# Optimization experiments

Hardware: AMD Instinct MI355X
Metric: run time of the kernel (lower is better)

The kernel has to match this reference:

```python
import jax, jax.numpy as jnp
from jax import lax


D_MODEL = 1024
BATCH = 4
SEQ = 8192
DEPTH = 4
DEC_BATCH = 2
DEC_SEQ = 16384

N_MEM = 256
XA_HEADS = 4
XA_HEAD_DIM = 128
XA_WIDTH = XA_HEADS * XA_HEAD_DIM
CHUNK = 128
SGU_WIDTH = 1536
SGU_GROUPS = 8
SGU_GROUP_DIM = SGU_WIDTH // SGU_GROUPS
MLA_HEADS = 8
Q_LORA = 256
KV_LORA = 128
QK_NOPE = 128
QK_ROPE = 64
V_HEAD = 128
ROPE_THETA = 10000.0
Q_BLOCK = 128
D_FF = 2816
N_SGU_LAYERS = (DEPTH + 1) // 2
N_MLA_LAYERS = DEPTH // 2
NORM_EPS = 1e-6


def rms_norm(x, g):
    xf = x.astype(jnp.float32)
    y = xf * lax.rsqrt(jnp.mean(xf * xf, axis=-1, keepdims=True) + NORM_EPS)
    return (y * g.astype(jnp.float32)).astype(x.dtype)


def swiglu(h, w_in, w_out):
    gu = h @ w_in
    g, u = gu[..., :D_FF], gu[..., D_FF:]
    return (jax.nn.silu(g) * u) @ w_out


def rope_tables(seq_len):
    inv_freq = 1.0 / (ROPE_THETA ** (jnp.arange(0, QK_ROPE, 2, dtype=jnp.float32) / QK_ROPE))
    ang = jnp.arange(seq_len, dtype=jnp.float32)[:, None] * inv_freq[None, :]
    return jnp.cos(ang), jnp.sin(ang)


def apply_rope(x, cos, sin):
    half = x.shape[-1] // 2
    x1, x2 = x[..., :half], x[..., half:]
    c = cos.astype(x.dtype)
    s = sin.astype(x.dtype)
    return jnp.concatenate([x1 * c - x2 * s, x1 * s + x2 * c], axis=-1)


def memory_kv(mem, g, w):
    b, m, _ = mem.shape
    kv = rms_norm(mem, g) @ w
    k, v = kv[..., :XA_WIDTH], kv[..., XA_WIDTH:]
    return (k.reshape(b, m, XA_HEADS, XA_HEAD_DIM), v.reshape(b, m, XA_HEADS, XA_HEAD_DIM))


def memory_attention(q, mem_k, mem_v):
    b, s, _ = q.shape
    q = q.reshape(b, s, XA_HEADS, XA_HEAD_DIM) * (XA_HEAD_DIM ** -0.5)
    sc = jnp.einsum('bshd,bmhd->bhsm', q, mem_k, preferred_element_type=jnp.float32)
    p = jax.nn.softmax(sc, axis=-1).astype(mem_v.dtype)
    o = jnp.einsum('bhsm,bmhd->bshd', p, mem_v)
    return o.reshape(b, s, XA_WIDTH)


def sgu_mixer(h, mem_k, mem_v, w_in, v_norm, w_s, b_s, w_out):
    b, s, _ = h.shape
    proj = h @ w_in
    uv = jax.nn.gelu(proj[..., :2 * SGU_WIDTH])
    u, v = uv[..., :SGU_WIDTH], uv[..., SGU_WIDTH:]
    v = rms_norm(v, v_norm).reshape(b, s // CHUNK, CHUNK, SGU_GROUPS, SGU_GROUP_DIM)
    mixed = jnp.einsum('gpq,bnqgc->bnpgc', w_s, v) + b_s.T[None, None, :, :, None]
    gated = u * mixed.reshape(b, s, SGU_WIDTH)
    xa = memory_attention(proj[..., 2 * SGU_WIDTH:], mem_k, mem_v)
    return jnp.concatenate([gated, xa], axis=-1) @ w_out


def mla_mixer(h, mem_k, mem_v, cos, sin, w_in, q_norm, w_uq, kv_norm, w_uk, w_uv, w_out):
    b, s, _ = h.shape
    o1 = Q_LORA
    o2 = o1 + KV_LORA
    o3 = o2 + QK_ROPE
    proj = h @ w_in
    c_q = rms_norm(proj[..., :o1], q_norm)
    c_kv = rms_norm(proj[..., o1:o2], kv_norm)
    k_rope = apply_rope(proj[..., o2:o3], cos, sin)
    q = (c_q @ w_uq).reshape(b, s, MLA_HEADS, QK_NOPE + QK_ROPE)
    q_rope = apply_rope(q[..., QK_NOPE:], cos[:, None, :], sin[:, None, :])
    q_lat = jnp.einsum('bshn,chn->bshc', q[..., :QK_NOPE], w_uk)
    q_full = jnp.concatenate([q_lat, q_rope], axis=-1) * ((QK_NOPE + QK_ROPE) ** -0.5)
    k_full = jnp.concatenate([c_kv, k_rope], axis=-1)
    dk = KV_LORA + QK_ROPE
    q_blocks = q_full.reshape(b, s // Q_BLOCK, Q_BLOCK, MLA_HEADS, dk).transpose(1, 0, 2, 3, 4)

    def attend(qb):
        sc = jnp.einsum('bqhd,bkd->bhqk', qb, k_full, preferred_element_type=jnp.float32)
        p = jax.nn.softmax(sc, axis=-1).astype(c_kv.dtype)
        return jnp.einsum('bhqk,bkc->bqhc', p, c_kv)

    o_lat = lax.map(attend, q_blocks).transpose(1, 0, 2, 3, 4).reshape(b, s, MLA_HEADS, KV_LORA)
    o = jnp.einsum('bshc,chv->bshv', o_lat, w_uv).reshape(b, s, MLA_HEADS * V_HEAD)
    xa = memory_attention(proj[..., o3:], mem_k, mem_v)
    return jnp.concatenate([o, xa], axis=-1) @ w_out


def trunk(x, mem, p):
    cos, sin = rope_tables(x.shape[1])
    for i in range(DEPTH):
        j = i // 2
        x = x + 0.5 * swiglu(rms_norm(x, p['ffn1_norm'][i]), p['ffn1_w_in'][i], p['ffn1_w_out'][i])
        mem_k, mem_v = memory_kv(mem, p['mem_norm'][i], p['w_mem_kv'][i])
        h = rms_norm(x, p['mix_norm'][i])
        if i % 2 == 0:
            x = x + sgu_mixer(h, mem_k, mem_v, p['sgu_w_in'][j], p['sgu_v_norm'][j],
                              p['sgu_w_s'][j], p['sgu_b_s'][j], p['sgu_w_out'][j])
        else:
            x = x + mla_mixer(h, mem_k, mem_v, cos, sin, p['mla_w_in'][j], p['mla_q_norm'][j],
                              p['mla_w_uq'][j], p['mla_kv_norm'][j], p['mla_w_uk'][j],
                              p['mla_w_uv'][j], p['mla_w_out'][j])
        x = x + 0.5 * swiglu(rms_norm(x, p['ffn2_norm'][i]), p['ffn2_w_in'][i], p['ffn2_w_out'][i])
    return rms_norm(x, p['final_norm'])


def setup_inputs(seed: int = 0) -> dict:
    key = jax.random.key(seed)
    ks = jax.random.split(key, 32)

    def nrm(k, shape, scale):
        return jax.random.normal(k, shape, jnp.float32) * scale

    def gain(k, shape):
        return 1.0 + 0.02 * jax.random.normal(k, shape, jnp.float32)

    sgu_in = 2 * SGU_WIDTH + XA_WIDTH
    mla_in = Q_LORA + KV_LORA + QK_ROPE + XA_WIDTH
    return {
        'x_prompt': nrm(ks[0], (BATCH, SEQ, D_MODEL), 1.0),
        'x_sample': nrm(ks[1], (DEC_BATCH, DEC_SEQ, D_MODEL), 1.0),
        'mem_prompt': nrm(ks[2], (BATCH, N_MEM, D_MODEL), 1.0),
        'mem_sample': nrm(ks[3], (DEC_BATCH, N_MEM, D_MODEL), 1.0),
        'ffn1_norm': gain(ks[4], (DEPTH, D_MODEL)),
        'ffn1_w_in': nrm(ks[5], (DEPTH, D_MODEL, 2 * D_FF), D_MODEL ** -0.5),
        'ffn1_w_out': nrm(ks[6], (DEPTH, D_FF, D_MODEL), D_FF ** -0.5),
        'mix_norm': gain(ks[7], (DEPTH, D_MODEL)),
        'mem_norm': gain(ks[8], (DEPTH, D_MODEL)),
        'w_mem_kv': nrm(ks[9], (DEPTH, D_MODEL, 2 * XA_WIDTH), D_MODEL ** -0.5),
        'ffn2_norm': gain(ks[10], (DEPTH, D_MODEL)),
        'ffn2_w_in': nrm(ks[11], (DEPTH, D_MODEL, 2 * D_FF), D_MODEL ** -0.5),
        'ffn2_w_out': nrm(ks[12], (DEPTH, D_FF, D_MODEL), D_FF ** -0.5),
        'sgu_w_in': nrm(ks[13], (N_SGU_LAYERS, D_MODEL, sgu_in), D_MODEL ** -0.5),
        'sgu_v_norm': gain(ks[14], (N_SGU_LAYERS, SGU_WIDTH)),
        'sgu_w_s': nrm(ks[15], (N_SGU_LAYERS, SGU_GROUPS, CHUNK, CHUNK), 0.5 * CHUNK ** -0.5),
        'sgu_b_s': 1.0 + nrm(ks[16], (N_SGU_LAYERS, SGU_GROUPS, CHUNK), 0.02),
        'sgu_w_out': nrm(ks[17], (N_SGU_LAYERS, SGU_WIDTH + XA_WIDTH, D_MODEL), (SGU_WIDTH + XA_WIDTH) ** -0.5),
        'mla_w_in': nrm(ks[18], (N_MLA_LAYERS, D_MODEL, mla_in), D_MODEL ** -0.5),
        'mla_q_norm': gain(ks[19], (N_MLA_LAYERS, Q_LORA)),
        'mla_w_uq': nrm(ks[20], (N_MLA_LAYERS, Q_LORA, MLA_HEADS * (QK_NOPE + QK_ROPE)), Q_LORA ** -0.5),
        'mla_kv_norm': gain(ks[21], (N_MLA_LAYERS, KV_LORA)),
        'mla_w_uk': nrm(ks[22], (N_MLA_LAYERS, KV_LORA, MLA_HEADS, QK_NOPE), KV_LORA ** -0.5),
        'mla_w_uv': nrm(ks[23], (N_MLA_LAYERS, KV_LORA, MLA_HEADS, V_HEAD), KV_LORA ** -0.5),
        'mla_w_out': nrm(ks[24], (N_MLA_LAYERS, MLA_HEADS * V_HEAD + XA_WIDTH, D_MODEL), (MLA_HEADS * V_HEAD + XA_WIDTH) ** -0.5),
        'final_norm': gain(ks[25], (D_MODEL,)),
    }


def reference(x_prompt, x_sample, mem_prompt, mem_sample, ffn1_norm, ffn1_w_in, ffn1_w_out,
              mix_norm, mem_norm, w_mem_kv, ffn2_norm, ffn2_w_in, ffn2_w_out,
              sgu_w_in, sgu_v_norm, sgu_w_s, sgu_b_s, sgu_w_out,
              mla_w_in, mla_q_norm, mla_w_uq, mla_kv_norm, mla_w_uk, mla_w_uv, mla_w_out,
              final_norm):
    p = {
        'ffn1_norm': ffn1_norm, 'ffn1_w_in': ffn1_w_in, 'ffn1_w_out': ffn1_w_out,
        'mix_norm': mix_norm, 'mem_norm': mem_norm, 'w_mem_kv': w_mem_kv,
        'ffn2_norm': ffn2_norm, 'ffn2_w_in': ffn2_w_in, 'ffn2_w_out': ffn2_w_out,
        'sgu_w_in': sgu_w_in, 'sgu_v_norm': sgu_v_norm, 'sgu_w_s': sgu_w_s,
        'sgu_b_s': sgu_b_s, 'sgu_w_out': sgu_w_out,
        'mla_w_in': mla_w_in, 'mla_q_norm': mla_q_norm, 'mla_w_uq': mla_w_uq,
        'mla_kv_norm': mla_kv_norm, 'mla_w_uk': mla_w_uk, 'mla_w_uv': mla_w_uv,
        'mla_w_out': mla_w_out, 'final_norm': final_norm,
    }
    y_prompt = trunk(x_prompt, mem_prompt, p)
    y_sample = trunk(x_sample, mem_sample, p)
    return (y_prompt, y_sample)
```

## Files before the change

### kernel.hip

```cpp
#include <hip/hip_runtime.h>
#include <hip/hip_cooperative_groups.h>
#include <cstdio>
#include <cstdint>
namespace cg = cooperative_groups;

#define LAS __attribute__((address_space(3)))
typedef unsigned short bf16_t;
typedef short bf16x8 __attribute__((ext_vector_type(8)));
typedef short s16x4 __attribute__((ext_vector_type(4)));
typedef float f32x4 __attribute__((ext_vector_type(4)));
typedef float f32x16 __attribute__((ext_vector_type(16)));
typedef unsigned u32x2 __attribute__((ext_vector_type(2)));
typedef unsigned u32x4 __attribute__((ext_vector_type(4)));

constexpr int NTOK = 65536, TPROMPT = 32768, DM = 1024, DFF = 2816;
constexpr int NCU = 256, NTHR = 512;
constexpr float EPS = 1e-6f;
#ifndef XLO
#define XLO 0
#endif
constexpr int XLD = 2048;
constexpr int HID_LD = 2816, P_LD = 2048, C2_LD = 2048, QF_LD = 1536, K_LD = 192;
constexpr int LDS_STAGE = 131072, LDS_TOTAL = 163840, LDS_ST = 131072, LDS_TAB = 159488;

// ... 516 lines not shown
        RESC(alB); __syncthreads();
        SBAR(); qkt<MLA>(pA0, pA1, K_lds, KR_lds, qr, ql, r32, hi);
        finishSM(pB0, pB1, alB, l_reg, pa0, pa1, pa2, pa3); SBAR();
        if (SD == 1 || j + 3 < NT) SLOAD(SE, (j + 1 + SD) * 64); SBAR();
        pv_d0(o, vb0 + SHM_V, pa0, pa1, pa2, pa3); partialSM<MLA>(pA0, pA1, m_reg, mnA, alA);
        __syncthreads(); SWAIT(); SWRITE(1, SO);
        RESC(alA); __syncthreads();
    }
    SBAR(); qkt<MLA>(pB0, pB1, K_lds + SHM_K, KR_lds + SHM_KR, qr, ql, r32, hi);
    finishSM(pA0, pA1, alA, l_reg, pa0, pa1, pa2, pa3); SBAR();
    pv_d0(o, vb0, pa0, pa1, pa2, pa3); partialSM<MLA>(pB0, pB1, m_reg, mnB, alB);
    __syncthreads(); RESC(alB);
    finishSM(pB0, pB1, alB, l_reg, pa0, pa1, pa2, pa3); SBAR();
    pv_d0(o, vb0 + SHM_V, pa0, pa1, pa2, pa3);
    if (hi == 0) li_l[r32] = l_reg; asm volatile("s_waitcnt lgkmcnt(0)" ::: "memory");
    float rli[16];
#pragma unroll
    for (int r = 0; r < 16; ++r) rli[r] = __builtin_amdgcn_rcpf(li_l[crow(r, hi)]);
    if (do_store) {
#pragma unroll
        for (int r = 0; r < 16; ++r) { const int orow = crow(r, hi);
#pragma unroll
            for (int d0 = 0; d0 < 4; ++d0) gst<bf16_t>(Ow + (size_t)orow * ldo + d0 * 32 + r32, f2bf(o[d0][r] * rli[r])); }
    }
    __syncthreads();
#undef SLOAD
#undef SWRITE
#undef SWAIT
#undef RESC
}


constexpr int TB3 = 40960, AL3_WS = 3 * TB3;
static_assert(AL3_WS + 2048 <= LDS_ST, "DMA attention ring overflows into the statistics");
__device__ __forceinline__ void qkt12(f32x16& p0, f32x16& p1, const char* Ks, const char* KRs, const bf16x8* qr, int r32, int hi) {
    p0 = f32x16{}; p1 = f32x16{};
#pragma unroll
    for (int d0 = 0; d0 < 8; ++d0) { const int cb = (d0 * 16 + hi * 8) * 2;
        const bf16x8 b0 = *reinterpret_cast<const bf16x8*>(Ks + KSWZ(r32, cb));
        const bf16x8 b1 = *reinterpret_cast<const bf16x8*>(Ks + KSWZ(32 + r32, cb));
        p0 = __builtin_amdgcn_mfma_f32_32x32x16_bf16(b0, qr[d0], p0, 0, 0, 0);
        p1 = __builtin_amdgcn_mfma_f32_32x32x16_bf16(b1, qr[d0], p1, 0, 0, 0); }
#pragma unroll
    for (int d0 = 0; d0 < 4; ++d0) { const int cb = (d0 * 16 + hi * 8) * 2;
        const bf16x8 b0 = *reinterpret_cast<const bf16x8*>(KRs + KRSWZ(r32, cb));
        const bf16x8 b1 = *reinterpret_cast<const bf16x8*>(KRs + KRSWZ(32 + r32, cb));
        p0 = __builtin_amdgcn_mfma_f32_32x32x16_bf16(b0, qr[8 + d0], p0, 0, 0, 0);
        p1 = __builtin_amdgcn_mfma_f32_32x32x16_bf16(b1, qr[8 + d0], p1, 0, 0, 0); }
}
template <bool MLA, int ldq, int ldk, int ldo>
__device__ __forceinline__ void attn_dma(const bf16_t* __restrict__ Qw, const bf16_t* __restrict__ Kg, const bf16_t* __restrict__ Vg, int seq, bf16_t* __restrict__ Ow, bool do_store, char* lds, const int tid) {
    constexpr int RB = ldk * 2, NQ = MLA ? 12 : 8;
    const int wid = __builtin_amdgcn_readfirstlane(tid >> 6), lane = tid & 63, r32 = lane & 31, hi = lane >> 5;
    float* ws = (float*)(lds + AL3_WS) + wid * 64; float* li_l = ws; float* al_l = ws + 32;
    float m_reg = -1e30f, l_reg = 0; f32x16 o[4] = {}; bf16x8 qr[NQ];
    const bf16_t* Ql = Qw + (size_t)r32 * ldq + hi * 8;
#pragma unroll
    for (int d0 = 0; d0 < NQ; ++d0) qr[d0] = gld<bf16x8>(Ql + d0 * 16);
    unsigned voffK, voffV, voffR;
    { const int G = wid * 64 + lane, row = G >> 4, sl = G & 15; voffK = (unsigned)(row * RB + ((sl ^ (row & 15)) * 16)); }
    { const int G = wid * 64 + lane, sub = G >> 5, r = G & 31, kk = (sub >> 2) * 8 + (r >> 2), k = (kk & ~0xC) | ((kk & 4) << 1) | ((kk & 8) >> 1), c = (sub & 3) * 32 + (r & 3) * 8;
      voffV = (unsigned)(k * RB + c * 2); }
    { const int G = wid * 64 + lane, row = G >> 3, sl = G & 7; voffR = (unsigned)(row * RB + 256 + ((sl ^ ((row >> 1) & 7)) * 16)); }
    const int vrd = v_rd_base(lane);
    LAS unsigned char* ldsl = (LAS unsigned char*)lds;
#define DMA3(boff, t) do { const char* _tb = (const char*)Kg + (size_t)(t) * (64 * RB); const char* _tv = MLA ? _tb : (const char*)Vg + (size_t)(t) * (64 * RB); LAS unsigned char* _lb = ldsl + (boff) + wid * 1024; \
        __builtin_amdgcn_global_load_lds((const unsigned*)(_tb + voffK), (LAS unsigned*)(_lb), 16, 0, 0); \
        __builtin_amdgcn_global_load_lds((const unsigned*)(_tb + 32 * RB + voffK), (LAS unsigned*)(_lb + 8192), 16, 0, 0); \
        __builtin_amdgcn_global_load_lds((const unsigned*)(_tv + voffV), (LAS unsigned*)(_lb + 16384), 16, 0, 0); \
        __builtin_amdgcn_global_load_lds((const unsigned*)(_tv + 32 * RB + voffV), (LAS unsigned*)(_lb + 24576), 16, 0, 0); \
        if constexpr (MLA) __builtin_amdgcn_global_load_lds((const unsigned*)(_tb + voffR), (LAS unsigned*)(_lb + 32768), 16, 0, 0); } while (0)
#define QKT3(P0, P1, boff) do { if constexpr (MLA) qkt12(P0, P1, lds + (boff), lds + (boff) + 32768, qr, r32, hi); else qkt<false>(P0, P1, lds + (boff), nullptr, qr, nullptr, r32, hi); } while (0)
#define RESC3(a) do { if (__any((a) < 1.f)) { if (hi == 0) al_l[r32] = (a); asm volatile("s_waitcnt lgkmcnt(0)" ::: "memory"); \
    _Pragma("unroll") for (int d = 0; d < 4; ++d) _Pragma("unroll") for (int r = 0; r < 16; ++r) o[d][r] *= al_l[crow(r, hi)]; } } while (0)
#define VB3(boff) ((int)(uintptr_t)(lds + (boff) + 16384) + vrd)
    f32x16 pA0, pA1, pB0, pB1; float mnA, mnB, alA, alB; bf16x8 pa0, pa1, pa2, pa3; const int NT = seq / 64;
    int bp = 0, bc = TB3, bn = 2 * TB3;
    DMA3(0, 0); DMA3(TB3, 1);
    asm volatile("s_waitcnt vmcnt(0)" ::: "memory"); __syncthreads();
    QKT3(pA0, pA1, 0); partialSM<MLA>(pA0, pA1, m_reg, mnA, alA);
    for (int j = 1; j + 1 < NT; j += 2) {
        DMA3(bn, j + 1);
        QKT3(pB0, pB1, bc);
        finishSM(pA0, pA1, alA, l_reg, pa0, pa1, pa2, pa3);
        pv_d0(o, VB3(bp), pa0, pa1, pa2, pa3); partialSM<MLA>(pB0, pB1, m_reg, mnB, alB);
        asm volatile("s_waitcnt vmcnt(0)" ::: "memory"); __syncthreads();
        RESC3(alB);
        { const int t_ = bp; bp = bc; bc = bn; bn = t_; }
        if (j + 2 < NT) DMA3(bn, j + 2);
        QKT3(pA0, pA1, bc);
        finishSM(pB0, pB1, alB, l_reg, pa0, pa1, pa2, pa3);
        pv_d0(o, VB3(bp), pa0, pa1, pa2, pa3); partialSM<MLA>(pA0, pA1, m_reg, mnA, alA);
        asm volatile("s_waitcnt vmcnt(0)" ::: "memory"); __syncthreads();
        RESC3(alA);
        { const int t_ = bp; bp = bc; bc = bn; bn = t_; }
    }
    SBAR(); QKT3(pB0, pB1, bc);
    finishSM(pA0, pA1, alA, l_reg, pa0, pa1, pa2, pa3); SBAR();
    pv_d0(o, VB3(bp), pa0, pa1, pa2, pa3); partialSM<MLA>(pB0, pB1, m_reg, mnB, alB);
    RESC3(alB);
    finishSM(pB0, pB1, alB, l_reg, pa0, pa1, pa2, pa3); SBAR();
    pv_d0(o, VB3(bc), pa0, pa1, pa2, pa3);
    if (hi == 0) li_l[r32] = l_reg; asm volatile("s_waitcnt lgkmcnt(0)" ::: "memory");
    float rli[16];
#pragma unroll
    for (int r = 0; r < 16; ++r) rli[r] = __builtin_amdgcn_rcpf(li_l[crow(r, hi)]);
    if (do_store) {
#pragma unroll
    for (int r = 0; r < 16; ++r) { const int orow = crow(r, hi);
#pragma unroll
        for (int d0 = 0; d0 < 4; ++d0) gst<bf16_t>(Ow + (size_t)orow * ldo + d0 * 32 + r32, f2bf(o[d0][r] * rli[r])); }
    }
    __syncthreads();
#undef QKT3
#undef DMA3
#undef RESC3
#undef VB3
}

enum { MAP_PLAIN = 0, MAP_FFN_IN, MAP_SGU_IN, MAP_MLA_IN };
__device__ __forceinline__ int map_col(int mode, int n0) {
    if (mode == MAP_FFN_IN) { const int pn = n0 >> 8, w = n0 & 255; return (w >> 7) * DFF + pn * 128 + (w & 127); }
    if (mode == MAP_SGU_IN) { return n0 < 1536 ? n0 : (n0 < 2048 ? 3072 + (n0 - 1536) : 1536 + (n0 - 2048)); }
    if (mode == MAP_MLA_IN) { return n0 < 448 ? n0 : (n0 < 512 ? -1 : 448 + (n0 - 512)); }
    return n0;
}
__device__ __forceinline__ int cvtT(const float* __restrict__ src, int sld, int K, int N, bf16_t* __restrict__ dst, const float* __restrict__ gain, float scale, int mode, float* tile, const int tid, int& tnext, int tbase) {
    const int ntk = K / 64, ntn = N / 256, tx = tid & 63, ty = tid >> 6;
    for (; tnext < tbase + ntk * ntn; tnext += NCU) {
        const int t = tnext - tbase, nb = t / ntk, kb = t % ntk; const int sc = map_col(mode, nb * 256 + (tx >> 4) * 64);
        __syncthreads();
        f32x4 v[8];
#pragma unroll
        for (int ps = 0; ps < 8; ++ps) { v[ps] = (f32x4){0.f, 0.f, 0.f, 0.f}; if (sc >= 0) v[ps] = gld<f32x4>(src + (size_t)(kb * 64 + ps * 8 + ty) * sld + sc + (tx & 15) * 4); }
#pragma unroll
        for (int ps = 0; ps < 8; ++ps) { const int kk = ps * 8 + ty; const float g = gain ? gld<float>(gain + kb * 64 + kk) * scale : scale; *(f32x4*)(tile + kk * 260 + tx * 4) = v[ps] * g; }
        __syncthreads();
#pragma unroll
        for (int q = 0; q < 4; ++q) {
            const int item = q * 512 + tid, n = item & 255, k8 = (item >> 8) * 8;
            u32x4 w;
            w[0] = cvtpk(tile[(k8 + 0) * 260 + n], tile[(k8 + 1) * 260 + n]); w[1] = cvtpk(tile[(k8 + 2) * 260 + n], tile[(k8 + 3) * 260 + n]);
            w[2] = cvtpk(tile[(k8 + 4) * 260 + n], tile[(k8 + 5) * 260 + n]); w[3] = cvtpk(tile[(k8 + 6) * 260 + n], tile[(k8 + 7) * 260 + n]);
            gst<u32x4>(dst + (size_t)(nb * 256 + n) * K + kb * 64 + k8, w);
        }
    }
    return tbase + ntk * ntn;
}

enum { OP_PREP = 0, OP_GSYNC, OP_G_MEMKV, OP_G_FFN1, OP_G_FFN2, OP_G_SGU_IN, OP_MIX, OP_MEMATT, OP_G_SGU_OUT, OP_G_MLA_IN, OP_KVPOST, OP_G_MLA_Q, OP_MLA_ATT, OP_G_MLA_OUT, OP_FINAL };
#define PC(op, l, sub) (unsigned char)((op) | ((l) << 4) | ((sub) << 6))
#define SGU_LAYER(l) PC(OP_G_FFN1, l, 0), PC(OP_G_FFN2, l, 0), PC(OP_G_SGU_IN, l, 0), PC(OP_MIX, l, 0), PC(OP_MEMATT, l, 0), PC(OP_G_SGU_OUT, l, 0), PC(OP_G_FFN1, l, 1), PC(OP_G_FFN2, l, 1)
#define MLA_LAYER(l) PC(OP_G_FFN1, l, 0), PC(OP_G_FFN2, l, 0), PC(OP_G_MLA_IN, l, 0), PC(OP_KVPOST, l, 0), PC(OP_G_MLA_Q, l, 0), PC(OP_GSYNC, l, 0), PC(OP_MLA_ATT, l, 0), PC(OP_MEMATT, l, 0), PC(OP_G_MLA_OUT, l, 0), PC(OP_G_FFN1, l, 1), PC(OP_G_FFN2, l, 1)
constexpr int NPROG = 46;
__constant__ unsigned char PROG[NPROG] = {
    PC(OP_PREP, 0, 0), PC(OP_GSYNC, 0, 0), PC(OP_G_MEMKV, 0, 0), PC(OP_GSYNC, 0, 0),
    SGU_LAYER(0), MLA_LAYER(1),
    PC(OP_GSYNC, 0, 0), PC(OP_PREP, 2, 0), PC(OP_GSYNC, 0, 0),
    SGU_LAYER(2), MLA_LAYER(3),
    PC(OP_FINAL, 0, 0) };

__global__ __launch_bounds__(512, 2) void fwd_megakernel(Params p) {
    extern __shared__ __attribute__((aligned(16))) unsigned char shm[];
    cg::grid_group grid = cg::this_grid();
    const int cu = blockIdx.x;
    LAS unsigned char* lds = (LAS unsigned char*)shm;
    float* st = (float*)(shm + LDS_ST);
    float* st_rsx = st, *st_rv = st + 256, *st_rq = st + 512, *st_xacc = st + 1024, *st_vacc = st + 2048, *st_qacc = st + 3072;
    float* tile = (float*)shm;
    const float** tab = (const float**)(shm + LDS_TAB);
    if (threadIdx.x < 26) tab[threadIdx.x] = p.in[threadIdx.x];
    __syncthreads();
#define PIN(i) as_global(((const float* volatile*)tab)[i])
    grid.sync();
    int nsync = 0;
    for (int pc = 0; pc < NPROG; ++pc) {
        int tid = threadIdx.x; asm volatile("" : "+v"(tid));
        const int wid = tid >> 6, lane = tid & 63;
        unsigned char* ws = p.ws; float* outp = p.out; asm volatile("" : "+s"(ws), "+s"(outp)); ws = as_global(ws); outp = as_global(outp);
        bf16_t* X = (bf16_t*)outp;
        unsigned char* slab = ws + WS_SCR + (size_t)cu * SLAB;
        bf16_t* HID = (bf16_t*)(slab + SCR_HID);
        bf16_t* Pb = (bf16_t*)(slab + SCR_P);
        bf16_t* VT = (bf16_t*)(slab + SCR_VT);
        bf16_t* QF = (bf16_t*)(slab + SCR_QF);
        bf16_t* C2 = (bf16_t*)(slab + SCR_C2);
        bf16_t* KB = (bf16_t*)(ws + WS_KBUF);
        bf16_t* MEMKV = (bf16_t*)(ws + WS_MEMKV);
        float* kvraw = (float*)(C2 + 256);
        const float* rcos = (const float*)(ws + WS_ROPE); const float* rsin = rcos + 16384 * 32;
        const size_t hstepTok = (size_t)TPROMPT * 2;
        const size_t hstepLoc = (size_t)128 * 2;

#ifdef RUN_UNTIL
        if (pc >= RUN_UNTIL && pc != NPROG - 1) continue;
#endif
        const int code = PROG[pc], op = code & 15, l = (code >> 4) & 3, sub = (code >> 6) & 1, dup = code >> 7, j = l >> 1;
        unsigned char* slot = ws + ((l & 1) ? WS_SLOTB : WS_SLOTA);
        const bool is_gemm = (op == OP_G_MEMKV || op == OP_G_FFN1 || op == OP_G_FFN2 || op == OP_G_SGU_IN || op == OP_G_SGU_OUT || op == OP_G_MLA_IN || op == OP_G_MLA_Q || op == OP_G_MLA_OUT);
        if (is_gemm) {
            GemmArgs g{}; Epi e{}; e.cu = cu; e.ws = ws; e.out = outp; e.st = st; e.alpha = 1.f; bool run = true;
            if (op == OP_G_MEMKV) {
                run = cu < 96; const int ll = cu / 24, rem = cu % 24, rb = rem >> 2, pn = rem & 3;
                g.A = (const bf16_t*)(ws + WS_MEMN) + (size_t)rb * 256 * 1024; g.hstepA = (size_t)128 * 1024 * 2; g.lda = 1024;
                g.Bt = (const bf16_t*)(ws + WS_MEMW) + ((size_t)ll * 1024 + pn * 256) * 1024; g.K = 1024; g.nN = 1;
                e.mode = EP_MEMKV;
            } else if (op == OP_G_FFN1) {
                g.A = X + (size_t)cu * 128 * XLD; g.hstepA = hstepTok * XLD; g.lda = XLD; g.Bt = (const bf16_t*)(slot + (sub == 0 ? SL_F1I : SL_F2I)); g.K = 1024; g.nN = 22;
                e.mode = EP_FFN1;
            } else if (op == OP_G_FFN2) {
                g.A = HID; g.hstepA = hstepLoc * HID_LD; g.lda = HID_LD; g.Bt = (const bf16_t*)(slot + (sub == 0 ? SL_F1O : SL_F2O)); g.K = 2816; g.nN = 4;
                e.mode = EP_XUPD; e.alpha = dup ? 0.f : 0.5f;
            } else if (op == OP_G_SGU_IN) {
                g.A = X + (size_t)cu * 128 * XLD; g.hstepA = hstepTok * XLD; g.lda = XLD; g.Bt = (const bf16_t*)(slot + SG_IN); g.K = 1024; g.nN = 14;
                e.mode = EP_SGU_IN;
                if (tid < 256) { st_vacc[tid] = 0.f; st_vacc[256 + tid] = 0.f; st_vacc[512 + tid] = 0.f; st_vacc[768 + tid] = 0.f; }
            } else if (op == OP_G_SGU_OUT) {
                g.A = Pb; g.hstepA = hstepLoc * P_LD; g.lda = P_LD; g.Bt = (const bf16_t*)(slot + SG_OUT); g.K = 2048; g.nN = 4;
                e.mode = EP_XUPD; e.alpha = 1.0f;
            } else if (op == OP_G_MLA_IN) {
                g.A = X + (size_t)cu * 128 * XLD; g.hstepA = hstepTok * XLD; g.lda = XLD; g.Bt = (const bf16_t*)(slot + ML_IN); g.K = 1024; g.nN = 4;
                e.mode = EP_MLA_IN;
                if (tid < 256) { st_qacc[tid] = 0.f; st_qacc[256 + tid] = 0.f; st_qacc[512 + tid] = 0.f; st_qacc[768 + tid] = 0.f; }
            } else if (op == OP_G_MLA_Q) {
                g.A = C2; g.hstepA = hstepLoc * C2_LD; g.lda = C2_LD; g.Bt = (const bf16_t*)(slot + ML_Q); g.K = 256; g.nN = 6;
                e.mode = EP_MLA_Q;
            } else {
                g.A = C2; g.hstepA = hstepLoc * C2_LD; g.lda = C2_LD; g.Bt = (const bf16_t*)(slot + ML_OUT); g.K = 1536; g.nN = 4;
                e.mode = EP_XUPD; e.alpha = 1.0f;
            }
            __syncthreads();
            if (run) gemm_phase(lds, g, e, tid);
            if (tid < 256) {
                if (e.mode == EP_XUPD) { st_rsx[tid] = rsqrtf(((st_xacc[tid] + st_xacc[256 + tid]) + (st_xacc[512 + tid] + st_xacc[768 + tid])) * (1.f / 1024.f) + EPS); st_xacc[tid] = 0.f; st_xacc[256 + tid] = 0.f; st_xacc[512 + tid] = 0.f; st_xacc[768 + tid] = 0.f; }
                else if (e.mode == EP_SGU_IN) st_rv[tid] = rsqrtf(((st_vacc[tid] + st_vacc[256 + tid]) + (st_vacc[512 + tid] + st_vacc[768 + tid])) * (1.f / 1536.f) + EPS);
                else if (e.mode == EP_MLA_IN) st_rq[tid] = rsqrtf(((st_qacc[tid] + st_qacc[256 + tid]) + (st_qacc[512 + tid] + st_qacc[768 + tid])) * (1.f / 256.f) + EPS);
            }
            __syncthreads();
        } else if (op == OP_GSYNC) {
            __builtin_amdgcn_fence(__ATOMIC_RELEASE, "agent"); asm volatile("s_waitcnt vmcnt(0) lgkmcnt(0)" ::: "memory");
            __syncthreads();
            ++nsync;
            if (tid == 0) {
                unsigned* bar = (unsigned*)(ws + WS_BAR);
                __hip_atomic_fetch_add(bar, 1u, __ATOMIC_RELAXED, __HIP_MEMORY_SCOPE_AGENT);
                while (__hip_atomic_load(bar, __ATOMIC_RELAXED, __HIP_MEMORY_SCOPE_AGENT) < (unsigned)(NCU * nsync)) __builtin_amdgcn_s_sleep(4);
            }
            __syncthreads();
            __builtin_amdgcn_fence(__ATOMIC_ACQUIRE, "agent"); asm volatile("s_waitcnt vmcnt(0) lgkmcnt(0)" ::: "memory");
            __syncthreads();
        } else if (op == OP_PREP) {
            const int nitems = (l == 0) ? 16 : 12; int tnext = cu, tbase = 0;
            for (int item = 0; item < nitems; ++item) {
                const float* src; int sld, K, N, mode = MAP_PLAIN; bf16_t* dst; const float* gain = nullptr; bool skip = false;
                if (item < 12) {
                    const int ll = l + item / 6, m = item % 6; unsigned char* sl = ws + ((ll & 1) ? WS_SLOTB : WS_SLOTA); const int jj = ll >> 1;
                    if (m == 0 || m == 2) { src = PIN(m == 0 ? 5 : 11) + (size_t)ll * 1024 * 5632; sld = 5632; K = 1024; N = 5632; dst = (bf16_t*)(sl + (m == 0 ? SL_F1I : SL_F2I)); gain = PIN(m == 0 ? 4 : 10) + ll * 1024; mode = MAP_FFN_IN; }
                    else if (m == 1 || m == 3) { src = PIN(m == 1 ? 6 : 12) + (size_t)ll * 2816 * 1024; sld = 1024; K = 2816; N = 1024; dst = (bf16_t*)(sl + (m == 1 ? SL_F1O : SL_F2O)); }
                    else if (m == 4) {
                        if ((ll & 1) == 0) { src = PIN(13) + (size_t)jj * 1024 * 3584; sld = 3584; K = 1024; N = 3584; dst = (bf16_t*)(sl + SG_IN); gain = PIN(7) + ll * 1024; mode = MAP_SGU_IN; }
                        else { src = PIN(18) + (size_t)jj * 1024 * 960; sld = 960; K = 1024; N = 1024; dst = (bf16_t*)(sl + ML_IN); gain = PIN(7) + ll * 1024; mode = MAP_MLA_IN; }
                    } else {
                        if ((ll & 1) == 0) { src = PIN(17) + (size_t)jj * 2048 * 1024; sld = 1024; K = 2048; N = 1024; dst = (bf16_t*)(sl + SG_OUT); }
                        else { skip = true; src = nullptr; sld = K = N = 64; dst = nullptr; }
                    }
                } else { const int ll = item - 12; src = PIN(9) + (size_t)ll * 1024 * 1024; sld = 1024; K = 1024; N = 1024; dst = (bf16_t*)(ws + WS_MEMW) + (size_t)ll * 1024 * 1024; gain = PIN(8) + ll * 1024; }
                if (!skip) tbase = cvtT(src, sld, K, N, dst, gain, 1.f, mode, tile, tid, tnext, tbase);
            }
            __syncthreads();
            const size_t gt = (size_t)cu * NTHR + tid, gn = (size_t)NCU * NTHR;
            {
                const int jj = l >> 1; const float* wsp = PIN(15) + (size_t)jj * 8 * 128 * 128; bf16_t* d = (bf16_t*)(ws + WS_SLOTA + SG_WS);
                for (size_t i = gt; i < (size_t)8 * 128 * 128; i += gn) d[i] = f2bf(wsp[i]);
            }
            {
                const int jj = l >> 1; unsigned char* sl = ws + WS_SLOTB;
                const float* wuq = PIN(20) + (size_t)jj * 256 * 1536; const float* wuk = PIN(22) + (size_t)jj * 128 * 8 * 128; const float* qn = PIN(19) + jj * 256;
                bf16_t* dq = (bf16_t*)(sl + ML_Q); const float qs = 0.07216878364870322f;
                for (size_t i = gt; i < (size_t)1536 * 256; i += gn) {
                    const int n = (int)(i >> 8), k = (int)(i & 255); float v;
                    if (n < 1024) { const int h = n >> 7, c = n & 127; const float* a = wuq + (size_t)k * 1536 + h * 192; const float* b = wuk + ((size_t)c * 8 + h) * 128; float sacc = 0.f;
                        for (int d = 0; d < 128; d += 4) { const f32x4 x = *(const f32x4*)(a + d), y = *(const f32x4*)(b + d); sacc += x[0] * y[0] + x[1] * y[1] + x[2] * y[2] + x[3] * y[3]; } v = sacc; }
                    else { const int rem = n - 1024, t = rem >> 8, w = rem & 255, half = w >> 7, hh = (w & 127) >> 5, j2 = w & 31; v = wuq[(size_t)k * 1536 + (4 * t + hh) * 192 + 128 + 32 * half + j2]; }
                    dq[i] = f2bf(v * qn[k] * qs);
                }
                const float* wuv = PIN(23) + (size_t)jj * 128 * 8 * 128; const float* wo = PIN(24) + (size_t)jj * 1536 * 1024; bf16_t* dout = (bf16_t*)(sl + ML_OUT);
                for (size_t i = gt; i < (size_t)8 * 64 * 256; i += gn) {
                    const int n = (int)(i & 255) * 4, c = (int)((i >> 8) & 63) * 2, h = (int)(i >> 14);
                    const float* a0 = wuv + ((size_t)c * 8 + h) * 128; const float* a1 = a0 + 8 * 128; const float* b = wo + (size_t)(h * 128) * 1024 + n;
                    f32x4 s0 = {0.f, 0.f, 0.f, 0.f}, s1 = {0.f, 0.f, 0.f, 0.f};
#pragma unroll 8
                    for (int d = 0; d < 128; ++d) { const f32x4 bv = *(const f32x4*)(b + (size_t)d * 1024); s0 += bv * a0[d]; s1 += bv * a1[d]; }
                    const int kk = h * 128 + c;
#pragma unroll
                    for (int q = 0; q < 4; ++q) *(unsigned*)(dout + (size_t)(n + q) * 1536 + kk) = cvtpk(s0[q], s1[q]);
                }
                for (size_t i = gt; i < (size_t)512 * 256; i += gn) {
                    const int kk = 1024 + (int)(i >> 8), n = (int)(i & 255) * 4; const f32x4 v = *(const f32x4*)(wo + (size_t)kk * 1024 + n);
#pragma unroll
                    for (int q = 0; q < 4; ++q) dout[(size_t)(n + q) * 1536 + kk] = f2bf(v[q]);
                }
            }
            if (l == 0) {
                {
                    bf16_t* memn = (bf16_t*)(ws + WS_MEMN);
                    for (int r = cu * 8 + wid; r < 1536; r += NCU * 8) {
                        const float* src = r < 1024 ? PIN(2) + (size_t)r * 1024 : PIN(3) + (size_t)(r - 1024) * 1024;
                        f32x4 v[4]; float ss = 0.f;
#pragma unroll
                        for (int q = 0; q < 4; ++q) { v[q] = *(const f32x4*)(src + q * 256 + lane * 4); ss += v[q][0] * v[q][0] + v[q][1] * v[q][1] + v[q][2] * v[q][2] + v[q][3] * v[q][3]; }
                        ss = wave_sum(ss); const float rs = rsqrtf(ss * (1.f / 1024.f) + EPS);
#pragma unroll
                        for (int q = 0; q < 4; ++q) { u32x2 w; w[0] = cvtpk(v[q][0] * rs, v[q][1] * rs); w[1] = cvtpk(v[q][2] * rs, v[q][3] * rs); *(u32x2*)(memn + (size_t)r * 1024 + q * 256 + lane * 4) = w; }
                    }
                }
                {
                    float* c = (float*)(ws + WS_ROPE); float* s = c + 16384 * 32;
                    for (int i = cu * NTHR + tid; i < 16384 * 32; i += NCU * NTHR) {
                        const int pos = i >> 5, jj = i & 31;
                        double bp = 1.0; for (int t = 0; t < jj; ++t) bp *= 1.333521432163324;
                        const float invf = 1.0f / (float)bp;
                        const float ang = (float)pos * invf;
                        const double ad = (double)ang, kq = rint(ad * 0.6366197723675814);
                        const double r = (ad - kq * 1.5707963267948966) - kq * 6.123233995736766e-17, r2 = r * r;
                        const double sr = r * (1.0 + r2 * (-1.0 / 6 + r2 * (1.0 / 120 + r2 * (-1.0 / 5040 + r2 * (1.0 / 362880 + r2 * (-1.0 / 39916800 + r2 * (1.0 / 6227020800.0)))))));
                        const double cr = 1.0 + r2 * (-0.5 + r2 * (1.0 / 24 + r2 * (-1.0 / 720 + r2 * (1.0 / 40320 + r2 * (-1.0 / 3628800 + r2 * (1.0 / 479001600.0 + r2 * (-1.0 / 87178291200.0)))))));
                        const int qd = ((int)kq) & 3;
                        const double sd = (qd == 0) ? sr : (qd == 1) ? cr : (qd == 2) ? -sr : -cr;
                        const double cd = (qd == 0) ? cr : (qd == 1) ? -sr : (qd == 2) ? -cr : sr;
                        c[i] = (float)cd; s[i] = (float)sd;
                    }
                }
                {
                    const float* xin0 = PIN(0); const float* xin1 = PIN(1);
                    for (int it = 0; it < 8; ++it) {
                        f32x4 v[4][4];
#pragma unroll
                        for (int u = 0; u < 4; ++u) { const int rr = wid + 8 * (4 * it + u), ai = rr >> 7, pr = rr & 127; const float* src = (ai ? xin1 : xin0) + ((size_t)cu * 128 + pr) * 1024;
#pragma unroll
                            for (int q = 0; q < 4; ++q) v[u][q] = gld<f32x4>(src + q * 256 + lane * 4); }
#pragma unroll
                        for (int u = 0; u < 4; ++u) { const int rr = wid + 8 * (4 * it + u), ai = rr >> 7, pr = rr & 127;
                            bf16_t* dst = X + ((size_t)ai * TPROMPT + (size_t)cu * 128 + pr) * XLD; float ss = 0.f;
#pragma unroll
                            for (int q = 0; q < 4; ++q) ss += v[u][q][0] * v[u][q][0] + v[u][q][1] * v[u][q][1] + v[u][q][2] * v[u][q][2] + v[u][q][3] * v[u][q][3];
                            ss = wave_sum(ss);
#pragma unroll
                            for (int q = 0; q < 4; ++q) {
                                u32x2 h, lo; h[0] = cvtpk(v[u][q][0], v[u][q][1]); h[1] = cvtpk(v[u][q][2], v[u][q][3]);
                                gst<u32x2>(dst + q * 256 + lane * 4, h);
                                if (XLO) { lo[0] = cvtpk(v[u][q][0] - bflo(h[0]), v[u][q][1] - bfhi(h[0])); lo[1] = cvtpk(v[u][q][2] - bflo(h[1]), v[u][q][3] - bfhi(h[1])); gst<u32x2>(dst + 1024 + q * 256 + lane * 4, lo); }
                            }
                            if (lane == 0) st_rsx[rr] = rsqrtf(ss * (1.f / 1024.f) + EPS);
                        }
                    }
                    if (tid < 256) { st_xacc[tid] = 0.f; st_xacc[256 + tid] = 0.f; st_xacc[512 + tid] = 0.f; st_xacc[768 + tid] = 0.f; }
                }
            }
        } else if (op == OP_MIX) {
#ifndef NO_MIX
            const int gi = wid, fr = lane & 15, fq = lane >> 4;
            const bf16_t* Wsg = (const bf16_t*)(slot + SG_WS) + (size_t)gi * 128 * 128;
            const float* vgain = PIN(14) + j * 1536 + gi * 192; const float* bs = PIN(16) + (size_t)j * 8 * 128 + gi * 128;
            for (int ai = 0; ai < 2; ++ai) {
                float rvq[4][8];
#pragma unroll
                for (int ks = 0; ks < 4; ++ks)
#pragma unroll
                    for (int i = 0; i < 8; ++i) rvq[ks][i] = st_rv[ai * 128 + ks * 32 + fq * 8 + i];
                const bf16_t* vtg = VT + ((size_t)ai * 1536 + gi * 192) * 128;
                for (int ph = 0; ph < 2; ++ph) {
                    bf16x8 bw[4][4];
#pragma unroll
                    for (int pb = 0; pb < 4; ++pb)
#pragma unroll
                        for (int ks = 0; ks < 4; ++ks) bw[pb][ks] = gld<bf16x8>(Wsg + (size_t)(ph * 64 + pb * 16 + fr) * 128 + ks * 32 + fq * 8);
                    for (int cb = 0; cb < 12; ++cb) {
                        bf16x8 af[4];
#pragma unroll
                        for (int ks = 0; ks < 4; ++ks) {
                            const u32x4 raw = gld<u32x4>(vtg + (size_t)(cb * 16 + fr) * 128 + ks * 32 + fq * 8);
                            u32x4 w;
#pragma unroll
                            for (int i = 0; i < 4; ++i) w[i] = cvtpk(bflo(raw[i]) * rvq[ks][2 * i], bfhi(raw[i]) * rvq[ks][2 * i + 1]);
                            af[ks] = *reinterpret_cast<bf16x8*>(&w);
                        }
                        f32x4 d[4];
#pragma unroll
                        for (int pb = 0; pb < 4; ++pb) { d[pb] = (f32x4){0.f, 0.f, 0.f, 0.f};
#pragma unroll
                            for (int ks = 0; ks < 4; ++ks) d[pb] = __builtin_amdgcn_mfma_f32_16x16x32_bf16(af[ks], bw[pb][ks], d[pb], 0, 0, 0); }
                        const f32x4 gn = gld<f32x4>(vgain + cb * 16 + fq * 4);
#pragma unroll
                        for (int pb = 0; pb < 4; ++pb) {
                            const int pr = ph * 64 + pb * 16 + fr; const float bb = gld<float>(bs + pr);
                            bf16_t* up = Pb + (size_t)(ai * 128 + pr) * P_LD + gi * 192 + cb * 16 + fq * 4;
                            const u32x2 uw = gld<u32x2>(up);
                            u32x2 w; w[0] = cvtpk(bflo(uw[0]) * (gn[0] * d[pb][0] + bb), bfhi(uw[0]) * (gn[1] * d[pb][1] + bb));
                            w[1] = cvtpk(bflo(uw[1]) * (gn[2] * d[pb][2] + bb), bfhi(uw[1]) * (gn[3] * d[pb][3] + bb));
                            gst<u32x2>(up, w);
                        }
                    }
                }
            }
            __syncthreads();
#endif
        } else if (op == OP_MEMATT) {
#ifndef NO_MEMATT
            static_assert(P_LD == C2_LD, "one row stride for both concat buffers"); bf16_t* buf = (l & 1) ? C2 : Pb; constexpr int ld = P_LD; const int qoff = (l & 1) ? 1024 : 1536;
            for (int it = 0; it < 8; ++it) {
                int t2 = tid; asm volatile("" : "+v"(t2)); const int wid = t2 >> 6;
                const int ai = it >> 2, h = it & 3; const int mb = ai ? 4 + (cu >> 7) : (cu >> 6);
                const bf16_t* kg = MEMKV + ((size_t)l * 1536 + mb * 256) * 1024 + h * 128;
                bf16_t* q = buf + (size_t)(ai * 128 + (wid & 3) * 32) * ld + qoff + h * 128;
                #if MLA_DMA
                attn_dma<false, P_LD, 1024, P_LD>(q, kg, kg + 512, 256, q, wid < 4, (char*)shm, t2);
#else
                attn_body<false, P_LD, 1024, P_LD>(q, kg, kg + 512, 256, q, wid < 4, (char*)shm, t2);
#endif
            }
#endif
        } else if (op == OP_KVPOST) {
            const float* kvg = PIN(21) + j * 128;
            const float g0 = gld<float>(kvg + lane * 2), g1 = gld<float>(kvg + lane * 2 + 1);
            for (int it = 0; it < 8; ++it) {
                float a0[4], a1[4], x1[4], x2[4], cc[4], sn[4];
#pragma unroll
                for (int u = 0; u < 4; ++u) { const int rr = wid + 8 * (4 * it + u), ai = rr >> 7, pr = rr & 127; const float* src = kvraw + (size_t)rr * (C2_LD / 2);
                    const int pos = (cu * 128 + pr) & (ai ? 16383 : 8191), l32 = lane & 31;
                    a0[u] = gld<float>(src + lane * 2); a1[u] = gld<float>(src + lane * 2 + 1);
                    x1[u] = gld<float>(src + 128 + l32); x2[u] = gld<float>(src + 160 + l32); cc[u] = gld<float>(rcos + pos * 32 + l32); sn[u] = gld<float>(rsin + pos * 32 + l32); }
#pragma unroll
                for (int u = 0; u < 4; ++u) { const int rr = wid + 8 * (4 * it + u), ai = rr >> 7, pr = rr & 127; const size_t g = (size_t)ai * TPROMPT + (size_t)cu * 128 + pr;
                    const float ss = wave_sum(a0[u] * a0[u] + a1[u] * a1[u]); const float rs = rsqrtf(ss * (1.f / 128.f) + EPS);
                    bf16_t* kd = KB + g * K_LD;
                    gst<unsigned>(kd + lane * 2, cvtpk(a0[u] * rs * g0, a1[u] * rs * g1));
                    if (lane < 32) { gst<bf16_t>(kd + 128 + lane, f2bf(x1[u] * cc[u] - x2[u] * sn[u])); gst<bf16_t>(kd + 160 + lane, f2bf(x1[u] * sn[u] + x2[u] * cc[u])); }
                }
            }
            __syncthreads();
        } else if (op == OP_MLA_ATT) {
#ifndef NO_MLAATT
            for (int it = 0; it < 8; ++it) {
                int t2 = tid; asm volatile("" : "+v"(t2)); const int wid = t2 >> 6;
                const int ai = it >> 2, hp = it & 3; const int seq = ai ? 16384 : 8192;
                const size_t g0 = (size_t)ai * TPROMPT + (size_t)cu * 128;
                const size_t s0 = (size_t)ai * TPROMPT + ((size_t)cu * 128 / seq) * seq;
                const int head = 2 * hp + (wid >> 2);
                const size_t lrow0 = (size_t)(ai * 128 + (wid & 3) * 32);
                #if MLA_DMA
                attn_dma<true, QF_LD, K_LD, C2_LD>(QF + lrow0 * QF_LD + head * 192, KB + s0 * K_LD, nullptr, seq, C2 + lrow0 * C2_LD + head * 128, true, (char*)shm, t2);
#else
                attn_body<true, QF_LD, K_LD, C2_LD>(QF + lrow0 * QF_LD + head * 192, KB + s0 * K_LD, nullptr, seq, C2 + lrow0 * C2_LD + head * 128, true, (char*)shm, t2);
#endif
            }
#endif
        } else {
            const float* fg = PIN(25);
            f32x4 gq[4];
#pragma unroll
            for (int q = 0; q < 4; ++q) gq[q] = gld<f32x4>(fg + q * 256 + lane * 4);
            for (int it = 0; it < 8; ++it) {
                u32x2 h[4][4], lo[4][4];
#pragma unroll
                for (int u = 0; u < 4; ++u) { const int rr = wid + 8 * (4 * it + u), ai = rr >> 7, pr = rr & 127; const bf16_t* row = X + ((size_t)ai * TPROMPT + (size_t)cu * 128 + pr) * XLD;
#pragma unroll
                    for (int q = 0; q < 4; ++q) { h[u][q] = gld<u32x2>(row + q * 256 + lane * 4); lo[u][q] = (u32x2){0u, 0u}; if (XLO) lo[u][q] = gld<u32x2>(row + 1024 + q * 256 + lane * 4); } }
                asm volatile("s_waitcnt vmcnt(0)" ::: "memory");
#pragma unroll
                for (int u = 0; u < 4; ++u) { const int rr = wid + 8 * (4 * it + u), ai = rr >> 7, pr = rr & 127; float* orow = (float*)(X + ((size_t)ai * TPROMPT + (size_t)cu * 128 + pr) * XLD); const float rs = st_rsx[rr];
#pragma unroll
                    for (int q = 0; q < 4; ++q) {
                        f32x4 y; y[0] = (bflo(h[u][q][0]) + bflo(lo[u][q][0])) * rs * gq[q][0]; y[1] = (bfhi(h[u][q][0]) + bfhi(lo[u][q][0])) * rs * gq[q][1];
                        y[2] = (bflo(h[u][q][1]) + bflo(lo[u][q][1])) * rs * gq[q][2]; y[3] = (bfhi(h[u][q][1]) + bfhi(lo[u][q][1])) * rs * gq[q][3];
                        gst<f32x4>(orow + q * 256 + lane * 4, y);
                    }
                }
            }
        }
    }
}

extern "C" void kernel_launch(void* const* d_in, const int* in_sizes, int n_in, void* d_out, int out_size, void* d_ws, size_t ws_size, hipStream_t stream) {
    static int ready = 0;
    if (ready == 0) {
        if (n_in != 26 || out_size != NTOK * DM || ws_size < WS_END) { fprintf(stderr, "kernel_launch: unexpected shapes (n_in %d out %d ws %zu need %zu)\n", n_in, out_size, ws_size, (size_t)WS_END); ready = -1; return; }
        if (hipFuncSetAttribute((const void*)fwd_megakernel, hipFuncAttributeMaxDynamicSharedMemorySize, LDS_TOTAL) != hipSuccess) { fprintf(stderr, "kernel_launch: hipFuncSetAttribute failed\n"); ready = -1; return; }
        int per_cu = 0; (void)hipOccupancyMaxActiveBlocksPerMultiprocessor(&per_cu, (const void*)fwd_megakernel, NTHR, LDS_TOTAL); (void)hipGetLastError();
        ready = 1;
    }
    if (ready < 0) return;
    Params p{};
    for (int i = 0; i < 26; ++i) p.in[i] = (const float*)d_in[i];
    p.out = (float*)d_out; p.ws = (unsigned char*)d_ws;
    if (hipMemsetAsync((unsigned char*)d_ws + WS_BAR, 0, 256, stream) != hipSuccess) { fprintf(stderr, "kernel_launch: memset of the barrier word failed\n"); return; }
    void* args[] = {&p};
    hipError_t e = hipLaunchCooperativeKernel((const void*)fwd_megakernel, dim3(NCU), dim3(NTHR), args, LDS_TOTAL, stream);
    if (e != hipSuccess) fprintf(stderr, "kernel_launch: cooperative launch failed: %s\n", hipGetErrorString(e));
}
```

Baseline: 21.02 ms.

## Fold RMS scale into mixing weights and keep all weights in registers

In the spatial-gating mix step, the per-token RMS scale is now applied once to the 128x128 mixing weight fragments, which are all held in registers (8x4 fragments). Before, the scale was applied to every V tile, and the weights were reloaded for each of two phases. The V fragments are then loaded raw once per column block and reused across both phases, which cuts redundant global loads and conversion arithmetic. Scheduling barriers are added to control instruction ordering. The rope table code also reads its polynomial constants through a volatile constant-memory array, likely to stop the compiler from folding or unrolling them. The larger register footprint may pressure occupancy, and the rounding order changes slightly.

Result: no change. 20.98 ms (-0.2%).

```diff
diff --git a/kernel.hip b/kernel.hip
--- a/kernel.hip
+++ b/kernel.hip
@@ -692,6 +692,9 @@
 #define PC(op, l, sub) (unsigned char)((op) | ((l) << 4) | ((sub) << 6))
 #define SGU_LAYER(l) PC(OP_G_FFN1, l, 0), PC(OP_G_FFN2, l, 0), PC(OP_G_SGU_IN, l, 0), PC(OP_MIX, l, 0), PC(OP_MEMATT, l, 0), PC(OP_G_SGU_OUT, l, 0), PC(OP_G_FFN1, l, 1), PC(OP_G_FFN2, l, 1)
 #define MLA_LAYER(l) PC(OP_G_FFN1, l, 0), PC(OP_G_FFN2, l, 0), PC(OP_G_MLA_IN, l, 0), PC(OP_KVPOST, l, 0), PC(OP_G_MLA_Q, l, 0), PC(OP_GSYNC, l, 0), PC(OP_MLA_ATT, l, 0), PC(OP_MEMATT, l, 0), PC(OP_G_MLA_OUT, l, 0), PC(OP_G_FFN1, l, 1), PC(OP_G_FFN2, l, 1)
+__constant__ double ROPEC[17] = { 1.333521432163324, 0.6366197723675814, 1.5707963267948966, 6.123233995736766e-17,
+    -1.0 / 6, 1.0 / 120, -1.0 / 5040, 1.0 / 362880, -1.0 / 39916800, 1.0 / 6227020800.0,
+    -0.5, 1.0 / 24, -1.0 / 720, 1.0 / 40320, -1.0 / 3628800, 1.0 / 479001600.0, -1.0 / 87178291200.0 };
 constexpr int NPROG = 46;
 __constant__ unsigned char PROG[NPROG] = {
     PC(OP_PREP, 0, 0), PC(OP_GSYNC, 0, 0), PC(OP_G_MEMKV, 0, 0), PC(OP_GSYNC, 0, 0),
@@ -858,13 +861,15 @@
                     float* c = (float*)(ws + WS_ROPE); float* s = c + 16384 * 32;
                     for (int i = cu * NTHR + tid; i < 16384 * 32; i += NCU * NTHR) {
                         const int pos = i >> 5, jj = i & 31;
-                        double bp = 1.0; for (int t = 0; t < jj; ++t) bp *= 1.333521432163324;
+                        const volatile double* rc = ROPEC;
+                        const double cB = rc[0];
+                        double bp = 1.0; for (int t = 0; t < jj; ++t) bp *= cB;
                         const float invf = 1.0f / (float)bp;
                         const float ang = (float)pos * invf;
-                        const double ad = (double)ang, kq = rint(ad * 0.6366197723675814);
-                        const double r = (ad - kq * 1.5707963267948966) - kq * 6.123233995736766e-17, r2 = r * r;
-                        const double sr = r * (1.0 + r2 * (-1.0 / 6 + r2 * (1.0 / 120 + r2 * (-1.0 / 5040 + r2 * (1.0 / 362880 + r2 * (-1.0 / 39916800 + r2 * (1.0 / 6227020800.0)))))));
-                        const double cr = 1.0 + r2 * (-0.5 + r2 * (1.0 / 24 + r2 * (-1.0 / 720 + r2 * (1.0 / 40320 + r2 * (-1.0 / 3628800 + r2 * (1.0 / 479001600.0 + r2 * (-1.0 / 87178291200.0)))))));
+                        const double ad = (double)ang, kq = rint(ad * rc[1]);
+                        const double r = (ad - kq * rc[2]) - kq * rc[3], r2 = r * r;
+                        const double sr = r * (1.0 + r2 * (rc[4] + r2 * (rc[5] + r2 * (rc[6] + r2 * (rc[7] + r2 * (rc[8] + r2 * rc[9]))))));
+                        const double cr = 1.0 + r2 * (rc[10] + r2 * (rc[11] + r2 * (rc[12] + r2 * (rc[13] + r2 * (rc[14] + r2 * (rc[15] + r2 * rc[16]))))));
                         const int qd = ((int)kq) & 3;
                         const double sd = (qd == 0) ? sr : (qd == 1) ? cr : (qd == 2) ? -sr : -cr;
                         const double cd = (qd == 0) ? cr : (qd == 1) ? -sr : (qd == 2) ? -cr : sr;
@@ -903,43 +908,45 @@
             const bf16_t* Wsg = (const bf16_t*)(slot + SG_WS) + (size_t)gi * 128 * 128;
             const float* vgain = PIN(14) + j * 1536 + gi * 192; const float* bs = PIN(16) + (size_t)j * 8 * 128 + gi * 128;
             for (int ai = 0; ai < 2; ++ai) {
-                float rvq[4][8];
-#pragma unroll
-                for (int ks = 0; ks < 4; ++ks)
-#pragma unroll
-                    for (int i = 0; i < 8; ++i) rvq[ks][i] = st_rv[ai * 128 + ks * 32 + fq * 8 + i];
+                bf16x8 bw[8][4];
+#pragma unroll
+                for (int ks = 0; ks < 4; ++ks) {
+                    float rv8[8];
+#pragma unroll
+                    for (int i = 0; i < 8; ++i) rv8[i] = st_rv[ai * 128 + ks * 32 + fq * 8 + i];
+#pragma unroll
+                    for (int pb = 0; pb < 8; ++pb) {
+                        const u32x4 raw = gld<u32x4>(Wsg + (size_t)(pb * 16 + fr) * 128 + ks * 32 + fq * 8);
+                        u32x4 w;
+#pragma unroll
+                        for (int i = 0; i < 4; ++i) w[i] = cvtpk(bflo(raw[i]) * rv8[2 * i], bfhi(raw[i]) * rv8[2 * i + 1]);
+                        bw[pb][ks] = *reinterpret_cast<bf16x8*>(&w);
+                    }
+                    __builtin_amdgcn_sched_barrier(0);
+                }
                 const bf16_t* vtg = VT + ((size_t)ai * 1536 + gi * 192) * 128;
-                for (int ph = 0; ph < 2; ++ph) {
-                    bf16x8 bw[4][4];
-#pragma unroll
-                    for (int pb = 0; pb < 4; ++pb)
-#pragma unroll
-                        for (int ks = 0; ks < 4; ++ks) bw[pb][ks] = gld<bf16x8>(Wsg + (size_t)(ph * 64 + pb * 16 + fr) * 128 + ks * 32 + fq * 8);
-                    for (int cb = 0; cb < 12; ++cb) {
-                        bf16x8 af[4];
-#pragma unroll
-                        for (int ks = 0; ks < 4; ++ks) {
-                            const u32x4 raw = gld<u32x4>(vtg + (size_t)(cb * 16 + fr) * 128 + ks * 32 + fq * 8);
-                            u32x4 w;
-#pragma unroll
-                            for (int i = 0; i < 4; ++i) w[i] = cvtpk(bflo(raw[i]) * rvq[ks][2 * i], bfhi(raw[i]) * rvq[ks][2 * i + 1]);
-                            af[ks] = *reinterpret_cast<bf16x8*>(&w);
+                bf16_t* const ubase = Pb + (size_t)(ai * 128 + fr) * P_LD + gi * 192 + fq * 4;
+                for (int cb = 0; cb < 12; ++cb) {
+                    bf16x8 af[4];
+#pragma unroll
+                    for (int ks = 0; ks < 4; ++ks) af[ks] = gld<bf16x8>(vtg + (size_t)(cb * 16 + fr) * 128 + ks * 32 + fq * 8);
+                    const f32x4 gn = gld<f32x4>(vgain + cb * 16 + fq * 4);
+#pragma unroll
+                    for (int ph = 0; ph < 2; ++ph) {
+                        u32x2 uw[4];
+#pragma unroll
+                        for (int pb = 0; pb < 4; ++pb) uw[pb] = gld<u32x2>(ubase + (size_t)((ph * 4 + pb) * 16) * P_LD + cb * 16);
+#pragma unroll
+                        for (int pb = 0; pb < 4; ++pb) {
+                            f32x4 d = {0.f, 0.f, 0.f, 0.f};
+#pragma unroll
+                            for (int ks = 0; ks < 4; ++ks) d = __builtin_amdgcn_mfma_f32_16x16x32_bf16(af[ks], bw[ph * 4 + pb][ks], d, 0, 0, 0);
+                            const float bbv = gld<float>(bs + (ph * 4 + pb) * 16 + fr);
+                            u32x2 w; w[0] = cvtpk(bflo(uw[pb][0]) * (gn[0] * d[0] + bbv), bfhi(uw[pb][0]) * (gn[1] * d[1] + bbv));
+                            w[1] = cvtpk(bflo(uw[pb][1]) * (gn[2] * d[2] + bbv), bfhi(uw[pb][1]) * (gn[3] * d[3] + bbv));
+                            gst<u32x2>(ubase + (size_t)((ph * 4 + pb) * 16) * P_LD + cb * 16, w);
                         }
-                        f32x4 d[4];
-#pragma unroll
-                        for (int pb = 0; pb < 4; ++pb) { d[pb] = (f32x4){0.f, 0.f, 0.f, 0.f};
-#pragma unroll
-                            for (int ks = 0; ks < 4; ++ks) d[pb] = __builtin_amdgcn_mfma_f32_16x16x32_bf16(af[ks], bw[pb][ks], d[pb], 0, 0, 0); }
-                        const f32x4 gn = gld<f32x4>(vgain + cb * 16 + fq * 4);
-#pragma unroll
-                        for (int pb = 0; pb < 4; ++pb) {
-                            const int pr = ph * 64 + pb * 16 + fr; const float bb = gld<float>(bs + pr);
-                            bf16_t* up = Pb + (size_t)(ai * 128 + pr) * P_LD + gi * 192 + cb * 16 + fq * 4;
-                            const u32x2 uw = gld<u32x2>(up);
-                            u32x2 w; w[0] = cvtpk(bflo(uw[0]) * (gn[0] * d[pb][0] + bb), bfhi(uw[0]) * (gn[1] * d[pb][1] + bb));
-                            w[1] = cvtpk(bflo(uw[1]) * (gn[2] * d[pb][2] + bb), bfhi(uw[1]) * (gn[3] * d[pb][3] + bb));
-                            gst<u32x2>(up, w);
-                        }
+                        __builtin_amdgcn_sched_barrier(0);
                     }
                 }
             }
```
